# Kernel optimization log

Hardware: AMD Instinct MI355X
Metric: run time of the kernel (lower is better)

The kernel has to match this reference:

```python
"""Hybrid parallel-head-group backbone for a diffusion / flow-matching generator over latent tokens.

Inputs:  x (BATCH, SEQ, D_MODEL) noisy latent tokens on a GRID_W-wide grid, c (BATCH, D_MODEL) conditioning,
         ctx (BATCH, CTX_LEN, D_MODEL) context tokens (un-noised prefix), c_ctx (D_MODEL,) learned context modulation vector,
         plus stacked per-layer weights.
Output:  (BATCH, SEQ, D_MODEL) final-RMSNormed latent stream after DEPTH layers.
Each layer: adaLN-modulated RMSNorm -> single combined input projection -> four parallel head groups
(short gated conv | 2-D Fourier | windowed GQA with sink + context keys | chunked spatial-gating MLP)
-> concat -> output projection -> gated residual; then adaLN-modulated RMSNorm -> SwiGLU -> gated residual.
"""
import jax, jax.numpy as jnp
from jax import lax

D_MODEL = 2048
BATCH = 16
SEQ = 2048
DEPTH = 4

GRID_W = 64
CTX_LEN = 256
EPS = 1e-6
NEG = -1e30

MIX_WIDTH = D_MODEL
CONV_WIDTH = MIX_WIDTH // 4
FOURIER_WIDTH = MIX_WIDTH // 4
FOURIER_GROUPS = 4
HEAD_DIM = 64
ATTN_WIDTH = MIX_WIDTH // 4
ATTN_HEADS = ATTN_WIDTH // HEAD_DIM
ATTN_KV_HEADS = ATTN_HEADS // 4
KV_WIDTH = ATTN_KV_HEADS * HEAD_DIM
WINDOW = 128
BLOCK = 128
SCALE = HEAD_DIM ** -0.5
ROPE_THETA = 10000.0
MLP_WIDTH = MIX_WIDTH // 4
MLP_GROUPS = 4
CHUNK = 128
D_FF = -(-8 * D_MODEL // (3 * 256)) * 256

OFF_AX = 0
OFF_AB = OFF_AX + CONV_WIDTH
OFF_AC = OFF_AB + CONV_WIDTH
OFF_F = OFF_AC + CONV_WIDTH
OFF_Q = OFF_F + FOURIER_WIDTH
OFF_K = OFF_Q + ATTN_WIDTH
OFF_V = OFF_K + KV_WIDTH
OFF_U = OFF_V + KV_WIDTH
OFF_MV = OFF_U + MLP_WIDTH
N_PROJ = OFF_MV + MLP_WIDTH


def rmsnorm(x, g):
    xf = x.astype(jnp.float32)
    y = xf * lax.rsqrt(jnp.mean(xf * xf, axis=-1, keepdims=True) + EPS)
    return (y * g.astype(jnp.float32)).astype(x.dtype)


def short_conv(xt, gb, gc, w_conv):
    z = gc * xt
    zp = jnp.pad(z, ((0, 0), (1, 1), (0, 0)))
    y = zp[:, :-2] * w_conv[0] + zp[:, 1:-1] * w_conv[1] + zp[:, 2:] * w_conv[2]
    return gb * y


def fourier_mix(z):
    b, n_pos, _ = z.shape
    zg = z.reshape(b, n_pos, FOURIER_GROUPS, FOURIER_WIDTH // FOURIER_GROUPS).astype(jnp.float32)
    f = jnp.fft.fftn(zg, axes=(1, 3), norm='ortho')
    return jnp.real(f).astype(z.dtype).reshape(b, n_pos, FOURIER_WIDTH)


def axial_rope(t, row, col):
    half = HEAD_DIM // 2
    quarter = half // 2
    inv = ROPE_THETA ** (-jnp.arange(quarter, dtype=jnp.float32) / quarter)

    def rot(ta, pos):
        ang = pos.astype(jnp.float32)[:, None] * inv[None, :]
        cs = jnp.cos(ang)[None, :, None, :].astype(t.dtype)
        sn = jnp.sin(ang)[None, :, None, :].astype(t.dtype)
        t1, t2 = ta[..., :quarter], ta[..., quarter:]
        return jnp.concatenate([t1 * cs - t2 * sn, t2 * cs + t1 * sn], axis=-1)

    return jnp.concatenate([rot(t[..., :half], row), rot(t[..., half:], col)], axis=-1)


def latent_attention(q, k, v, kc, vc, sink):
    b, n_pos = q.shape[0], q.shape[1]
    n_blk = n_pos // BLOCK
    lc = kc.shape[1]
    grp = ATTN_HEADS // ATTN_KV_HEADS
    qb = q.reshape(b, n_blk, BLOCK, ATTN_KV_HEADS, grp, HEAD_DIM)

    def band(t):
        tp = jnp.pad(t, ((0, 0), (BLOCK, BLOCK), (0, 0), (0, 0)))
        tp = tp.reshape(b, n_blk + 2, BLOCK, ATTN_KV_HEADS, HEAD_DIM)
        return jnp.concatenate([tp[:, :-2], tp[:, 1:-1], tp[:, 2:]], axis=2)

    kb, vb = band(k), band(v)
    s_loc = jnp.einsum('bnqkgd,bnjkd->bnkgqj', qb, kb).astype(jnp.float32) * SCALE
    s_ctx = jnp.einsum('bnqkgd,bckd->bnkgqc', qb, kc).astype(jnp.float32) * SCALE
    blk = jnp.arange(n_blk)[:, None, None]
    qpos = blk * BLOCK + jnp.arange(BLOCK)[None, :, None]
    kpos = (blk - 1) * BLOCK + jnp.arange(3 * BLOCK)[None, None, :]
    valid = (jnp.abs(qpos - kpos) <= WINDOW) & (kpos >= 0) & (kpos < n_pos)
    s_loc = jnp.where(valid[None, :, None, None], s_loc, NEG)
    sk = jnp.broadcast_to(sink.astype(jnp.float32).reshape(ATTN_KV_HEADS, grp)[None, None, :, :, None, None],
                          s_loc.shape[:-1] + (1,))
    probs = jax.nn.softmax(jnp.concatenate([s_loc, s_ctx, sk], axis=-1), axis=-1).astype(v.dtype)
    o = (jnp.einsum('bnkgqj,bnjkd->bnqkgd', probs[..., :3 * BLOCK], vb)
         + jnp.einsum('bnkgqc,bckd->bnqkgd', probs[..., 3 * BLOCK:3 * BLOCK + lc], vc))
    return o.reshape(b, n_pos, ATTN_WIDTH)


def context_attention(qc, kc, vc, sink):
    b, lc = qc.shape[0], qc.shape[1]
    grp = ATTN_HEADS // ATTN_KV_HEADS
    qg = qc.reshape(b, lc, ATTN_KV_HEADS, grp, HEAD_DIM)
    s = jnp.einsum('bqkgd,bckd->bkgqc', qg, kc).astype(jnp.float32) * SCALE
    sk = jnp.broadcast_to(sink.astype(jnp.float32).reshape(ATTN_KV_HEADS, grp)[None, :, :, None, None],
                          s.shape[:-1] + (1,))
    probs = jax.nn.softmax(jnp.concatenate([s, sk], axis=-1), axis=-1).astype(vc.dtype)
    o = jnp.einsum('bkgqc,bckd->bqkgd', probs[..., :lc], vc)
    return o.reshape(b, lc, ATTN_WIDTH)


def chunk_mlp(u, v, w_s, b_s):
    b, n_pos, _ = u.shape
    n_chunk = n_pos // CHUNK
    cg = MLP_WIDTH // MLP_GROUPS
    vf = v.reshape(b, n_chunk, CHUNK, MLP_GROUPS, cg).astype(jnp.float32)
    mu = jnp.mean(vf, axis=-1, keepdims=True)
    var = jnp.mean(jnp.square(vf - mu), axis=-1, keepdims=True)
    vn = ((vf - mu) * lax.rsqrt(var + EPS)).astype(v.dtype)
    mixed = jnp.einsum('gpq,bnqgc->bnpgc', w_s, vn) + b_s.T[None, None, :, :, None]
    return (u.reshape(b, n_chunk, CHUNK, MLP_GROUPS, cg) * mixed).reshape(b, n_pos, MLP_WIDTH)


def split_kv(pkv):
    b, n_pos = pkv.shape[0], pkv.shape[1]
    k = pkv[..., :KV_WIDTH].reshape(b, n_pos, ATTN_KV_HEADS, HEAD_DIM)
    v = pkv[..., KV_WIDTH:].reshape(b, n_pos, ATTN_KV_HEADS, HEAD_DIM)
    return k, v


def token_mixers(p, kc, vc, w_conv, w_s, b_s, sink, pos):
    b, n_pos = p.shape[0], p.shape[1]
    ya = short_conv(p[..., OFF_AX:OFF_AB], p[..., OFF_AB:OFF_AC], p[..., OFF_AC:OFF_F], w_conv)
    yb = fourier_mix(p[..., OFF_F:OFF_Q])
    q = p[..., OFF_Q:OFF_K].reshape(b, n_pos, ATTN_HEADS, HEAD_DIM)
    if pos is None:
        yc = context_attention(q, kc, vc, sink)
    else:
        row, col = pos
        k, v = split_kv(p[..., OFF_K:OFF_U])
        yc = latent_attention(axial_rope(q, row, col), axial_rope(k, row, col), v, kc, vc, sink)
    yd = chunk_mlp(jax.nn.gelu(p[..., OFF_U:OFF_MV]), jax.nn.gelu(p[..., OFF_MV:N_PROJ]), w_s, b_s)
    return jnp.concatenate([ya, yb, yc, yd], axis=-1)


def swiglu(h, w_gate, w_up, w_down):
    return (jax.nn.silu(h @ w_gate) * (h @ w_up)) @ w_down


def setup_inputs(seed: int = 0) -> dict:
    key = jax.random.key(seed)
    ks = jax.random.split(key, 18)
    f32 = jnp.float32
    nrm = lambda k, shape, s: jax.random.normal(k, shape, f32) * s
    return {
        'x': nrm(ks[0], (BATCH, SEQ, D_MODEL), 1.0),
        'c': nrm(ks[1], (BATCH, D_MODEL), 1.0),
        'ctx': nrm(ks[2], (BATCH, CTX_LEN, D_MODEL), 1.0),
        'c_ctx': nrm(ks[3], (D_MODEL,), 1.0),
        'w_ada': nrm(ks[4], (DEPTH, D_MODEL, 6 * D_MODEL), 0.5 * D_MODEL ** -0.5),
        'b_ada': nrm(ks[5], (DEPTH, 6 * D_MODEL), 0.02),
        'g_norm1': 1.0 + nrm(ks[6], (DEPTH, D_MODEL), 0.02),
        'w_in': nrm(ks[7], (DEPTH, D_MODEL, N_PROJ), D_MODEL ** -0.5),
        'w_conv': nrm(ks[8], (DEPTH, 3, CONV_WIDTH), 3 ** -0.5),
        'sink': nrm(ks[9], (DEPTH, ATTN_HEADS), 0.5),
        'w_s': nrm(ks[10], (DEPTH, MLP_GROUPS, CHUNK, CHUNK), CHUNK ** -0.5),
        'b_s': 1.0 + nrm(ks[11], (DEPTH, MLP_GROUPS, CHUNK), 0.1),
        'w_out': nrm(ks[12], (DEPTH, MIX_WIDTH, D_MODEL), MIX_WIDTH ** -0.5),
        'g_norm2': 1.0 + nrm(ks[13], (DEPTH, D_MODEL), 0.02),
        'w_gate': nrm(ks[14], (DEPTH, D_MODEL, D_FF), D_MODEL ** -0.5),
        'w_up': nrm(ks[15], (DEPTH, D_MODEL, D_FF), D_MODEL ** -0.5),
        'w_down': nrm(ks[16], (DEPTH, D_FF, D_MODEL), D_FF ** -0.5),
        'g_final': 1.0 + nrm(ks[17], (D_MODEL,), 0.02),
    }


def reference(x, c, ctx, c_ctx, w_ada, b_ada, g_norm1, w_in, w_conv, sink, w_s, b_s, w_out, g_norm2,
              w_gate, w_up, w_down, g_final):
    n_pos = x.shape[1]
    ROWS = n_pos // GRID_W
    row = jnp.repeat(jnp.arange(ROWS, dtype=jnp.int32), GRID_W)
    col = jnp.tile(jnp.arange(GRID_W, dtype=jnp.int32), ROWS)
    silu_c = jax.nn.silu(c)
    silu_cc = jax.nn.silu(c_ctx)
    xc = ctx
    for l in range(DEPTH):
        last = l == DEPTH - 1
        mod = (silu_c @ w_ada[l] + b_ada[l])[:, None, :]
        mod_c = silu_cc @ w_ada[l] + b_ada[l]
        sh1, sc1, gt1, sh2, sc2, gt2 = jnp.split(mod, 6, axis=-1)
        csh1, csc1, cgt1, csh2, csc2, cgt2 = jnp.split(mod_c, 6, axis=-1)
        h = rmsnorm(x, g_norm1[l]) * (1 + sc1) + sh1
        hc = rmsnorm(xc, g_norm1[l]) * (1 + csc1) + csh1
        if last:
            kc, vc = split_kv(hc @ w_in[l][:, OFF_K:OFF_U])
        else:
            pc = hc @ w_in[l]
            kc, vc = split_kv(pc[..., OFF_K:OFF_U])
            yc_ctx = token_mixers(pc, kc, vc, w_conv[l], w_s[l], b_s[l], sink[l], None)
            xc_new = xc + cgt1 * (yc_ctx @ w_out[l])
            hc2 = rmsnorm(xc_new, g_norm2[l]) * (1 + csc2) + csh2
            xc_next = xc_new + cgt2 * swiglu(hc2, w_gate[l], w_up[l], w_down[l])
        p = h @ w_in[l]
        y = token_mixers(p, kc, vc, w_conv[l], w_s[l], b_s[l], sink[l], (row, col))
        x = x + gt1 * (y @ w_out[l])
        h2 = rmsnorm(x, g_norm2[l]) * (1 + sc2) + sh2
        x = x + gt2 * swiglu(h2, w_gate[l], w_up[l], w_down[l])
        if not last:
            xc = xc_next
    return rmsnorm(x, g_final)
```

## Files before the change

### kernel.hip

```cpp
#include <hip/hip_runtime.h>
#include <cstdio>
#include <cstdint>
namespace pg8 {
#define PG8_LAS __attribute__((address_space(3)))
typedef unsigned short bf16_t;
typedef short bf16x8 __attribute__((ext_vector_type(8)));
typedef float f32x4 __attribute__((ext_vector_type(4)));
typedef unsigned u32x4 __attribute__((ext_vector_type(4)));
constexpr int BM = 256, BK = 64, HALF = 128, HTB = HALF * BK * 2  , STAGE_BYTES = 8 * HTB, NXCD = 8, WGM = 8;

__host__ __device__ __forceinline__ int lds_byte(int r, int c) { const int st = (r >> 4) * 2 + (c >> 5), rr = r & 15, cc = c & 31, ob = rr * 64 + cc * 2; return st * 1024 + (ob ^ (((ob >> 9) & 1) << 5)); }
__host__ __device__ __forceinline__ void stage_rc(int b, int& R, int& C) { const int st = b / 1024, sb = b % 1024, swz = sb ^ (((sb >> 9) & 1) << 5); R = (st >> 1) * 16 + swz / 64; C = (st & 1) * 32 + (swz % 64) / 2; }
__host__ __device__ __forceinline__ int perm32(int rho) { const int n = rho >> 4, i = rho & 15; return 8 * (i >> 2) + 4 * n + (i & 3); }

struct Unit { int pm, pn; };
struct Gemm { const bf16_t* A; const bf16_t* Bt; int M, N, K, lda, ldb; };

struct StaticOrder {
    int nM, nN, nwg, G, c;
    __host__ __device__ void init(int M, int N, int G_, int c_) { nM = M / BM; nN = N / BM; nwg = nM * nN; G = G_; c = c_; }
    __host__ __device__ bool next(int i, Unit& u) const {
        const long L = (long)i * G + c; if (L >= nwg) return false;
        int wgid = (int)L; { const int q = nwg / NXCD, r = nwg % NXCD, xcd = wgid % NXCD, off = wgid / NXCD; wgid = (xcd < r ? xcd * (q + 1) : r * (q + 1) + (xcd - r) * q) + off; }
        const int nig = WGM * nN, gid = wgid / nig, fm = gid * WGM, gsz = (nM - fm) < WGM ? (nM - fm) : WGM;
        u.pm = fm + ((wgid % nig) % gsz); u.pn = (wgid % nig) / gsz; return true;
    }
    __device__ __forceinline__ void a_ready(const Unit&) const {}
    __device__ __forceinline__ void done(const Unit&) const {}
};

__device__ __forceinline__ unsigned cvt_pk_bf16(float lo, float hi) { unsigned r; asm volatile("v_cvt_pk_bf16_f32 %0, %1, %2" : "=v"(r) : "v"(lo), "v"(hi)); return r; }
typedef float f32x2 __attribute__((ext_vector_type(2)));
__device__ __forceinline__ float silu_f(float x) { return x * __builtin_amdgcn_rcpf(1.0f + __expf(-x)); }
struct EpiP {
    static constexpr bool PERM = true, AFTER_DRAIN = false;
    bf16_t* O; int ldc;
    __device__ __forceinline__ void operator()(const f32x4 (&acc)[2][2][4][2], const Unit& u, int wr, int wc, int fr, int fq) const {
        const int row0 = u.pm * BM + wr * 64 + fr, col0 = u.pn * BM + wc * 32 + 8 * fq;
#pragma unroll
        for (int ai = 0; ai < 2; ++ai)
#pragma unroll
            for (int m = 0; m < 4; ++m) { bf16_t* rowp = O + (size_t)(row0 + ai * HALF + m * 16) * ldc + col0;
#pragma unroll
                for (int bj = 0; bj < 2; ++bj) { const f32x4 v0 = acc[ai][bj][m][0], v1 = acc[ai][bj][m][1];
                    u32x4 w; w.x = cvt_pk_bf16(v0[0], v0[1]); w.y = cvt_pk_bf16(v0[2], v0[3]); w.z = cvt_pk_bf16(v1[0], v1[1]); w.w = cvt_pk_bf16(v1[2], v1[3]);
                    *(u32x4*)(rowp + bj * HALF) = w; } }
    }
};
struct EpiRes {
    static constexpr bool PERM = false, AFTER_DRAIN = false;
    float* X; const float* modl; int goff;
    __device__ __forceinline__ void operator()(const f32x4 (&acc)[2][2][4][2], const Unit& u, int wr, int wc, int fr, int fq) const {
        const int b = u.pm < 128 ? (u.pm >> 3) : 16;
        const float* gate = modl + (size_t)b * 12288 + goff;
        const int row0 = u.pm * BM + wr * 64 + fr, col0 = u.pn * BM + wc * 32 + 4 * fq;
        f32x4 gv[2][2];
#pragma unroll
        for (int bj = 0; bj < 2; ++bj)
#pragma unroll
            for (int n = 0; n < 2; ++n) gv[bj][n] = *(const f32x4*)(gate + col0 + bj * HALF + n * 16);
#pragma unroll
        for (int ai = 0; ai < 2; ++ai)
#pragma unroll
            for (int m = 0; m < 4; ++m) { float* rowp = X + (size_t)(row0 + ai * HALF + m * 16) * 2048 + col0;
#pragma unroll
                for (int bj = 0; bj < 2; ++bj)
#pragma unroll
                    for (int n = 0; n < 2; ++n) { f32x4 v = *(const f32x4*)(rowp + bj * HALF + n * 16); v = v + gv[bj][n] * acc[ai][bj][m][n]; *(f32x4*)(rowp + bj * HALF + n * 16) = v; } }
    }
};
struct EpiGU {
    static constexpr bool PERM = true, AFTER_DRAIN = false;
    bf16_t* O;
    __device__ __forceinline__ void operator()(const f32x4 (&acc)[2][2][4][2], const Unit& u, int wr, int wc, int fr, int fq) const {
        const int row0 = u.pm * BM + wr * 64 + fr, col0 = u.pn * HALF + wc * 32 + 8 * fq;
#pragma unroll
        for (int ai = 0; ai < 2; ++ai)
#pragma unroll
            for (int m = 0; m < 4; ++m) { bf16_t* rowp = O + (size_t)(row0 + ai * HALF + m * 16) * 5632 + col0;
                const f32x4 g0 = acc[ai][0][m][0], g1 = acc[ai][0][m][1], u0 = acc[ai][1][m][0], u1 = acc[ai][1][m][1];
                u32x4 w;
                w.x = cvt_pk_bf16(silu_f(g0[0]) * u0[0], silu_f(g0[1]) * u0[1]); w.y = cvt_pk_bf16(silu_f(g0[2]) * u0[2], silu_f(g0[3]) * u0[3]);
                w.z = cvt_pk_bf16(silu_f(g1[0]) * u1[0], silu_f(g1[1]) * u1[1]); w.w = cvt_pk_bf16(silu_f(g1[2]) * u1[2], silu_f(g1[3]) * u1[3]);
// ... 175 lines not shown
constexpr size_t WS_WDN = WS_WGU + (size_t)DEPTH * NGU * D * 2;
constexpr size_t WS_MOD = WS_WDN + (size_t)DEPTH * D * DFF * 2;
constexpr size_t WS_MODP = al256(WS_MOD + (size_t)DEPTH * 17 * MODW * 4);
constexpr size_t WS_XS = al256(WS_MODP + (size_t)DEPTH * 8 * 17 * MODW * 4);
constexpr size_t WS_H = WS_XS + (size_t)MT * D * 4;
constexpr size_t WS_P = WS_H + (size_t)MT * D * 2;
constexpr size_t WS_Y = WS_P + (size_t)MT * NPROJ * 2;
constexpr size_t WS_HF = WS_P;
constexpr size_t WS_TT = WS_Y + (size_t)MT * D * 2;
static_assert(WS_HF + (size_t)MT * DFF * 2 <= WS_TT, "hf overlay");
constexpr size_t WS_TTC = WS_TT + (size_t)NBATCH * 512 * 4096 * 2;
constexpr size_t WS_DFTN = WS_TTC + (size_t)NBATCH * 512 * 512 * 2;
constexpr size_t WS_DFTC = WS_DFTN + (size_t)2048 * 4096 * 2;
constexpr size_t WS_ROPE = WS_DFTC + (size_t)256 * 512 * 2;
constexpr size_t WS_CSBD = WS_ROPE + (size_t)2048 * 32 * 8;
constexpr size_t WS_END = WS_CSBD + (size_t)1024 * 512 * 2;
constexpr int CW_BAR = 4096;

constexpr int LDS_BYTES = 147456;
constexpr int LDSCTL_OFF = 146432, MISC_OFF = LDSCTL_OFF;

#define LDS_WAIT() asm volatile("s_waitcnt lgkmcnt(0)" ::: "memory")
__device__ __forceinline__ float bf2f(unsigned b) { return __uint_as_float(b << 16); }
__device__ __forceinline__ unsigned f2bf(float f) { unsigned u = __float_as_uint(f); return (u + 0x7fffu + ((u >> 16) & 1u)) >> 16; }
__device__ __forceinline__ unsigned pk2(float lo, float hi) { return f2bf(lo) | (f2bf(hi) << 16); }
__device__ __forceinline__ void unpack8(const u32x4 w, float* o) {
    o[0] = __uint_as_float(w.x << 16); o[1] = __uint_as_float(w.x & 0xffff0000u); o[2] = __uint_as_float(w.y << 16); o[3] = __uint_as_float(w.y & 0xffff0000u);
    o[4] = __uint_as_float(w.z << 16); o[5] = __uint_as_float(w.z & 0xffff0000u); o[6] = __uint_as_float(w.w << 16); o[7] = __uint_as_float(w.w & 0xffff0000u);
}
__device__ __forceinline__ float wave_sum(float v) {
#pragma unroll
// ... 138 lines not shown
    for (size_t i = gtid; i < (size_t)256 * 512 / 8; i += NT) {
        const int k = (int)(i >> 6), n0 = (int)(i & 63) * 8; float v[8];
#pragma unroll
        for (int e = 0; e < 8; ++e) { const int np = n0 + e, n = np & 255, j = (k * n) & 255; const float x = (float)j * (1.0f / 128.0f); v[e] = np < 256 ? cospif(x) : -sinpif(x); }
        u32x4 o; o.x = pk2(v[0], v[1]); o.y = pk2(v[2], v[3]); o.z = pk2(v[4], v[5]); o.w = pk2(v[6], v[7]);
        *(u32x4*)(DFTC + i * 8) = o;
    }
    for (size_t i = gtid; i < (size_t)2048 * 32; i += NT) {
        const int pos = (int)(i >> 5), ii = (int)(i & 31), half = ii >> 4, fi = ii & 15;
        const float inv = exp2f(-(float)fi * (13.287712379549449f / 16.0f));
        const float ang = (float)(half ? (pos & 63) : (pos >> 6)) * inv;
        const float xr = ang * 0.3183098861837907f;
        ROPE[i] = (f32x2){cospif(xr), sinpif(xr)};
    }
}
__device__ __forceinline__ void p0_xs_init(const float* x, const float* ctx, float* xs, size_t gtid, size_t NT) {
    const size_t nl = (size_t)ML * D / 4, nt = (size_t)MT * D / 4;
    for (size_t i = gtid; i < nt; i += NT) { const f32x4 v = i < nl ? ((const f32x4*)x)[i] : ((const f32x4*)ctx)[i - nl]; ((f32x4*)xs)[i] = v; }
}
__device__ __forceinline__ void p1_mod(const float* __restrict__ modp, const float* __restrict__ b_ada, float* __restrict__ mod, size_t gtid, size_t NT) {
    for (size_t i = gtid; i < (size_t)DEPTH * 17 * MODW; i += NT) {
        const int l = (int)(i / (17 * MODW)), rn = (int)(i % (17 * MODW)), n = rn % MODW;
        float s = b_ada[l * MODW + n];
#pragma unroll
        for (int ks = 0; ks < 8; ++ks) s += modp[(size_t)(l * 8 + ks) * 17 * MODW + rn];
        mod[i] = s;
    }
}
__device__ __forceinline__ void norm_mod_rows(const float* __restrict__ xs, const float* __restrict__ gvec, const float* __restrict__ modl, int shoff, int scoff, bf16_t* __restrict__ H, int nrows, int gw, int NGW, int lane) {
    for (int row = gw; row < nrows; row += NGW) {
        const int b = row < ML ? (row >> 11) : 16;
        const f32x4* xr = (const f32x4*)(xs + (size_t)row * D) + lane;
        f32x4 v[8]; float ss = 0.f;
#pragma unroll
        for (int j = 0; j < 8; ++j) { v[j] = xr[64 * j]; ss += (v[j].x * v[j].x + v[j].y * v[j].y) + (v[j].z * v[j].z + v[j].w * v[j].w); }
        const float rstd = 1.0f / sqrtf(wave_sum(ss) * (1.0f / D) + EPS);
        const float* mrow = modl + (size_t)b * MODW;
#pragma unroll
        for (int j = 0; j < 8; ++j) { const int col = 4 * lane + 256 * j;
            const f32x4 g4 = *(const f32x4*)(gvec + col), sc4 = *(const f32x4*)(mrow + scoff + col), sh4 = *(const f32x4*)(mrow + shoff + col);
            const f32x4 o = (v[j] * rstd) * g4 * (sc4 + 1.0f) + sh4;
            u32x2 w; w.x = pk2(o.x, o.y); w.y = pk2(o.z, o.w);
            *(u32x2*)(H + (size_t)row * D + col) = w; }
    }
}
__device__ __forceinline__ void final_norm_rows(const float* __restrict__ xs, const float* __restrict__ gvec, float* __restrict__ out, int gw, int NGW, int lane) {
    for (int row = gw; row < ML; row += NGW) {
        const f32x4* xr = (const f32x4*)(xs + (size_t)row * D) + lane;
        f32x4 v[8]; float ss = 0.f;
#pragma unroll
        for (int j = 0; j < 8; ++j) { v[j] = xr[64 * j]; ss += (v[j].x * v[j].x + v[j].y * v[j].y) + (v[j].z * v[j].z + v[j].w * v[j].w); }
        const float rstd = 1.0f / sqrtf(wave_sum(ss) * (1.0f / D) + EPS);
#pragma unroll
        for (int j = 0; j < 8; ++j) { const int col = 4 * lane + 256 * j; const f32x4 g4 = *(const f32x4*)(gvec + col);
            *(f32x4*)(out + (size_t)row * D + col) = (v[j] * rstd) * g4; }
    }
}
__device__ __forceinline__ void mix_conv(const bf16_t* __restrict__ P, const float* __restrict__ wc  , bf16_t* __restrict__ Y, size_t gtid, size_t NT) {
    for (size_t it = gtid; it < (size_t)MT * 64; it += NT) {
        const int row = (int)(it >> 6), c0 = (int)(it & 63) * 8;
        int n, L; if (row < ML) { n = row & 2047; L = 2048; } else { n = (row - ML) & 255; L = 256; }
        const bf16_t* pr = P + (size_t)row * NPROJ;
        float xc[8], gc[8], gb[8], zp[8], zn[8], t0[8], t1[8];
        unpack8(*(const u32x4*)(pr + OFF_AX + c0), xc); unpack8(*(const u32x4*)(pr + OFF_AC + c0), gc); unpack8(*(const u32x4*)(pr + OFF_AB + c0), gb);
        if (n > 0) { unpack8(*(const u32x4*)(pr - NPROJ + OFF_AX + c0), t0); unpack8(*(const u32x4*)(pr - NPROJ + OFF_AC + c0), t1);
#pragma unroll
            for (int e = 0; e < 8; ++e) zp[e] = t0[e] * t1[e]; }
        else {
#pragma unroll
            for (int e = 0; e < 8; ++e) zp[e] = 0.f; }
        if (n < L - 1) { unpack8(*(const u32x4*)(pr + NPROJ + OFF_AX + c0), t0); unpack8(*(const u32x4*)(pr + NPROJ + OFF_AC + c0), t1);
#pragma unroll
            for (int e = 0; e < 8; ++e) zn[e] = t0[e] * t1[e]; }
        else {
// ... 102 lines not shown
                for (int db = 0; db < 4; ++db) { O[qblk][db] = O[qblk][db] * sc; O[qblk][db] = __builtin_amdgcn_mfma_f32_16x16x32_bf16(Vf[db], Pf, O[qblk][db], 0, 0, 0); }
            }
        }
    }
#pragma unroll
    for (int qblk = 0; qblk < 4; ++qblk) {
        float l = lsum[qblk]; l += __shfl_xor(l, 16); l += __shfl_xor(l, 32);
        const float rl = 1.0f / l;
        const int qpos = p0 + qblk * 16 + fr;
        const size_t rowq = isctx ? (size_t)ML + b * 256 + qpos : (size_t)b * 2048 + qpos;
        bf16_t* yp = Y + rowq * D + 1024 + h * 64 + 4 * fq;
#pragma unroll
        for (int db = 0; db < 4; ++db) { const f32x4 o = O[qblk][db] * rl; u32x2 w; w.x = pk2(o[0], o[1]); w.y = pk2(o[2], o[3]); *(u32x2*)(yp + 16 * db) = w; }
    }
}
__device__ __forceinline__ void mix_attn(const bf16_t* P, bf16_t* Y, const f32x2* rope, const float* sinkl, LAS unsigned char* lds, int vcu, int G, int tid) {
    for (int it = vcu; it < 512 + 64; it += G) {
        if (it < 512) { const int b = it >> 5, kvh = (it >> 4) & 1, qb = it & 15; attn_item(P, Y, rope, sinkl, b, kvh, qb, false, lds, tid); }
        else { const int r = it - 512, b = r >> 2, kvh = (r >> 1) & 1, qb = r & 1; attn_item(P, Y, rope, sinkl, b, kvh, qb, true, lds, tid); }
    }
    __syncthreads();
}
__device__ __forceinline__ void mix_mlp(const bf16_t* __restrict__ P, const float* __restrict__ w_s  , const float* __restrict__ b_s  , bf16_t* __restrict__ Y, LAS unsigned char* lds, int vcu, int G, int tid) {
    LAS float* vn = (LAS float*)lds; LAS float* wsm = vn + 128 * 128;
    for (int it = vcu; it < (MT / 128) * 4; it += G) {
        const int ch = it >> 2, g = it & 3; const size_t row0 = (size_t)ch * 128;
        __syncthreads();
        for (int i = tid; i < 128 * 128; i += NTHREADS) wsm[(i >> 7) * 129 + (i & 127)] = w_s[g * 16384 + i];
        const int p = tid >> 2, cp = tid & 3;
        const bf16_t* pr = P + (row0 + p) * NPROJ;
        { float vv[32];
#pragma unroll
          for (int j = 0; j < 4; ++j) unpack8(*(const u32x4*)(pr + OFF_MV + g * 128 + cp * 32 + 8 * j), vv + 8 * j);
          float s = 0.f;
#pragma unroll
          for (int i = 0; i < 32; ++i) { vv[i] = gelu_tanh(vv[i]); s += vv[i]; }
          s += __shfl_xor(s, 1); s += __shfl_xor(s, 2);
          const float mean = s * (1.0f / 128.0f); float qq = 0.f;
#pragma unroll
          for (int i = 0; i < 32; ++i) { vv[i] -= mean; qq += vv[i] * vv[i]; }
// ... 11 lines not shown
        const float bias = b_s[g * 128 + p];
        float uu[32];
#pragma unroll
        for (int j = 0; j < 4; ++j) unpack8(*(const u32x4*)(pr + OFF_U + g * 128 + cp * 32 + 8 * j), uu + 8 * j);
        bf16_t* yp = Y + (row0 + p) * D + 1536 + g * 128 + cp * 32;
#pragma unroll
        for (int i = 0; i < 32; i += 8) { float o[8];
#pragma unroll
            for (int e = 0; e < 8; ++e) o[e] = gelu_tanh(uu[i + e]) * (acc[i + e] + bias);
            u32x4 w; w.x = pk2(o[0], o[1]); w.y = pk2(o[2], o[3]); w.z = pk2(o[4], o[5]); w.w = pk2(o[6], o[7]);
            *(u32x4*)(yp + i) = w; }
    }
    __syncthreads();
}
constexpr int PH_LAYER0 = 2, PH_PER_LAYER = 8, PH_FINAL = PH_LAYER0 + DEPTH * PH_PER_LAYER, NPH = PH_FINAL + 1;
#ifndef MK_ONE_LAUNCH
#define MK_ONE_LAUNCH 1
#endif
struct Args { const float* in[18]; float* out; unsigned char* ws; int ph_lo, ph_hi, use_bar, pad; };
__global__ void __launch_bounds__(NTHREADS, 2) fwd(Args a) {
    extern __shared__ __attribute__((aligned(16))) unsigned char lds_raw[];
    LAS unsigned char* lds = (LAS unsigned char*)lds_raw;
    volatile LAS unsigned* MISC = (volatile LAS unsigned*)(lds + MISC_OFF);
    const int G = gridDim.x, bx = blockIdx.x, vcu = (G % 8 == 0) ? (bx % 8) * (G / 8) + bx / 8 : bx;
    const int NGW = G * NWAVES; const size_t NT = (size_t)G * NTHREADS;
#define TID_VARS int tid = threadIdx.x; asm volatile("" : "+v"(tid)); const int lane = tid & 63, wave = __builtin_amdgcn_readfirstlane(tid >> 6), gw = vcu * NWAVES + wave; const size_t gtid = (size_t)vcu * NTHREADS + tid; (void)lane; (void)gw; (void)gtid
    unsigned char* ws = a.ws;
    unsigned* ctl = (unsigned*)(ws + WS_CTL);
    for (int u = threadIdx.x; u < (LDS_BYTES - LDSCTL_OFF) / 4; u += NTHREADS) ((LAS unsigned*)(lds + LDSCTL_OFF))[u] = 0u;
    __syncthreads();
    XcdBarrier bar; bar.bar = ctl + CW_BAR; bar.x = 0; bar.st = nullptr;
    if (a.use_bar) bar = xcd_barrier_post(ctl + CW_BAR, MISC + 8);
    const int lo = a.ph_lo, hi = a.ph_hi;
#define IN(k) (lo <= (k) && (k) < hi)
#define SEAM(k) do { if (IN(k) && IN((k) + 1)) xcd_barrier(bar); } while (0)
    const float* x = a.in[0]; const float* cvec = a.in[1]; const float* ctx = a.in[2]; const float* c_ctx = a.in[3]; const float* w_ada = a.in[4]; const float* b_ada = a.in[5];
    const float* g_norm1 = a.in[6]; const float* w_in = a.in[7]; const float* w_conv = a.in[8]; const float* sink = a.in[9]; const float* w_s = a.in[10]; const float* b_s = a.in[11];
    const float* w_out = a.in[12]; const float* g_norm2 = a.in[13]; const float* w_gate = a.in[14]; const float* w_up = a.in[15]; const float* w_down = a.in[16]; const float* g_final = a.in[17];
    bf16_t* WIN = (bf16_t*)(ws + WS_WIN); bf16_t* WOUT = (bf16_t*)(ws + WS_WOUT); bf16_t* WGU = (bf16_t*)(ws + WS_WGU); bf16_t* WDN = (bf16_t*)(ws + WS_WDN);
    float* MOD = (float*)(ws + WS_MOD); float* MODP = (float*)(ws + WS_MODP); float* XS = (float*)(ws + WS_XS);
    bf16_t* H = (bf16_t*)(ws + WS_H); bf16_t* P = (bf16_t*)(ws + WS_P); bf16_t* Y = (bf16_t*)(ws + WS_Y); bf16_t* HF = (bf16_t*)(ws + WS_HF);
    bf16_t* TT = (bf16_t*)(ws + WS_TT); bf16_t* TTC = (bf16_t*)(ws + WS_TTC); bf16_t* DFTN = (bf16_t*)(ws + WS_DFTN); bf16_t* DFTC = (bf16_t*)(ws + WS_DFTC);
    f32x2* ROPE = (f32x2*)(ws + WS_ROPE); bf16_t* CSBD = (bf16_t*)(ws + WS_CSBD);

    if (IN(0)) { TID_VARS;
        LAS float* scr = (LAS float*)(lds + wave * 17408);
        p0_modp(cvec, c_ctx, w_ada, MODP, scr, gw, NGW, lane);
        p0_transposes(w_in, w_out, w_gate, w_up, w_down, WIN, WOUT, WGU, WDN, scr, gw, NGW, lane);
        p0_tables(DFTN, DFTC, CSBD, ROPE, gtid, NT);
        p0_xs_init(x, ctx, XS, gtid, NT);
        SEAM(0);
    }
    if (IN(1)) { TID_VARS; p1_mod(MODP, b_ada, MOD, gtid, NT); SEAM(1); }

    for (int l = 0; l < DEPTH; ++l) {
        const int pb = PH_LAYER0 + l * PH_PER_LAYER;
        const float* modl = MOD + (size_t)l * 17 * MODW;
        if (IN(pb + 0)) { TID_VARS; norm_mod_rows(XS, g_norm1 + l * D, modl, 0, D, H, MT, gw, NGW, lane); SEAM(pb + 0); }
        if (IN(pb + 1)) {
            pg8::Gemm g{H, WIN + (size_t)l * NPROJ * D, MT, NPROJ, D, D, D}; pg8::StaticOrder S; S.init(MT, NPROJ, G, bx);
            pg8::EpiP E{P, NPROJ};
            pg8::gemm_phase<pg8::EpiP, pg8::StaticOrder, true, true>(lds, g, S, E);
            SEAM(pb + 1);
        }
        if (IN(pb + 2)) {
            { pg8::Gemm g{CSBD, P + OFF_F, 1024, MT, 512, 512, NPROJ}; pg8::StaticOrder S; S.init(1024, MT, G, bx);
              pg8::EpiFour1 E{TT, TTC};
              pg8::gemm_phase<pg8::EpiFour1, pg8::StaticOrder, true, true>(lds, g, S, E); }
            TID_VARS;
            mix_conv(P, w_conv + (size_t)l * 3 * 512, Y, gtid, NT);
            mix_attn(P, Y, ROPE, sink + l * 8, lds, vcu, G, tid);
            mix_mlp(P, w_s + (size_t)l * 4 * 128 * 128, b_s + (size_t)l * 4 * 128, Y, lds, vcu, G, tid);
            SEAM(pb + 2);
        }
        if (IN(pb + 3)) {
            { pg8::Gemm g{DFTN, TT, 2048, 8192, 4096, 4096, 4096}; pg8::StaticOrder S; S.init(2048, 8192, G, bx);
              pg8::EpiFour E{Y, 1.0f / 512.0f, 0, 2048};
              pg8::gemm_phase<pg8::EpiFour, pg8::StaticOrder, true, true>(lds, g, S, E); }
            { pg8::Gemm g{DFTC, TTC, 256, 8192, 512, 512, 512}; pg8::StaticOrder S; S.init(256, 8192, G, bx);
              pg8::EpiFour E{Y, 0.005524271728019903f  , ML, 256};
              pg8::gemm_phase<pg8::EpiFour, pg8::StaticOrder, true, true>(lds, g, S, E); }
            SEAM(pb + 3);
        }
        if (IN(pb + 4)) {
            pg8::Gemm g{Y, WOUT + (size_t)l * D * D, MT, D, D, D, D}; pg8::StaticOrder S; S.init(MT, D, G, bx);
            pg8::EpiRes E{XS, modl, 2 * D};
            pg8::gemm_phase<pg8::EpiRes, pg8::StaticOrder, true, true>(lds, g, S, E);
            SEAM(pb + 4);
        }
        if (IN(pb + 5)) { TID_VARS; norm_mod_rows(XS, g_norm2 + l * D, modl, 3 * D, 4 * D, H, MT, gw, NGW, lane); SEAM(pb + 5); }
        if (IN(pb + 6)) {
            pg8::Gemm g{H, WGU + (size_t)l * NGU * D, MT, NGU, D, D, D}; pg8::StaticOrder S; S.init(MT, NGU, G, bx);
            pg8::EpiGU E{HF};
            pg8::gemm_phase<pg8::EpiGU, pg8::StaticOrder, true, true>(lds, g, S, E);
            SEAM(pb + 6);
        }
        if (IN(pb + 7)) {
            pg8::Gemm g{HF, WDN + (size_t)l * D * DFF, MT, D, DFF, DFF, DFF}; pg8::StaticOrder S; S.init(MT, D, G, bx);
            pg8::EpiRes E{XS, modl, 5 * D};
            pg8::gemm_phase<pg8::EpiRes, pg8::StaticOrder, true, true>(lds, g, S, E);
            SEAM(pb + 7);
        }
    }
    if (IN(PH_FINAL)) { TID_VARS; final_norm_rows(XS, g_final, a.out, gw, NGW, lane); }
#undef IN
#undef SEAM
}

extern "C" void kernel_launch(void* const* d_in, const int* in_sizes, int n_in, void* d_out, int out_size, void* d_ws, size_t ws_size, hipStream_t stream) {
    static int grid = 0;
    if (grid == 0) {
        if (n_in != 18 || in_sizes[0] != ML * D || out_size != ML * D || ws_size < WS_END) { fprintf(stderr, "kernel_launch: unexpected shapes: n_in %d in0 %d out %d ws %zu (need %zu)\n", n_in, n_in > 0 ? in_sizes[0] : -1, out_size, ws_size, (size_t)WS_END); grid = -1; return; }
        int dev = 0, cus = 0, per_cu = 0;
        if (hipGetDevice(&dev) != hipSuccess || hipDeviceGetAttribute(&cus, hipDeviceAttributeMultiprocessorCount, dev) != hipSuccess) { fprintf(stderr, "kernel_launch: device query failed\n"); grid = -1; return; }
        if (hipFuncSetAttribute((const void*)fwd, hipFuncAttributeMaxDynamicSharedMemorySize, LDS_BYTES) != hipSuccess) { fprintf(stderr, "kernel_launch: hipFuncSetAttribute failed\n"); grid = -1; return; }
        if (hipOccupancyMaxActiveBlocksPerMultiprocessor(&per_cu, (const void*)fwd, NTHREADS, LDS_BYTES) != hipSuccess || per_cu < 1) fprintf(stderr, "kernel_launch: note: occupancy query reports %d workgroups per CU\n", per_cu);
        (void)hipGetLastError();
        grid = cus;
    }
// ... 15 lines not shown
```

Before: 15.93 ms.

## Defer residual adds into norm phases and skip context work in last layer

Residual GEMM epilogues now write a gated bf16 delta buffer instead of doing a read-modify-write on the fp32 residual stream. The following norm phase fuses the residual add, RMSNorm and modulation, processing two rows per wave with cached modulation vectors, and the separate x/ctx copy into the residual buffer is removed. In the last layer, context-row GEMMs, attention items and the context Fourier GEMM are skipped, keeping only the 16 K/V tiles the latent attention needs. This cuts fp32 traffic and wasted context compute, but the deltas are now rounded to bf16 and a probe duplication macro is added.

```diff
diff --git a/kernel.hip b/kernel.hip
--- a/kernel.hip
+++ b/kernel.hip
@@ -29,6 +29,14 @@
     __device__ __forceinline__ void done(const Unit&) const {}
 };
 
+struct OrderIn : StaticOrder {
+    int extra;
+    __host__ __device__ bool next(int i, Unit& u) const {
+        const long L = (long)i * G + c; if (L < nwg) return StaticOrder::next(i, u);
+        const long j = L - nwg; if (j >= extra) return false;
+        u.pm = 128 + (int)j; u.pn = 10; return true;
+    }
+};
 __device__ __forceinline__ unsigned cvt_pk_bf16(float lo, float hi) { unsigned r; asm volatile("v_cvt_pk_bf16_f32 %0, %1, %2" : "=v"(r) : "v"(lo), "v"(hi)); return r; }
 typedef float f32x2 __attribute__((ext_vector_type(2)));
 __device__ __forceinline__ float silu_f(float x) { return x * __builtin_amdgcn_rcpf(1.0f + __expf(-x)); }
@@ -47,26 +55,26 @@
                     *(u32x4*)(rowp + bj * HALF) = w; } }
     }
 };
-struct EpiRes {
-    static constexpr bool PERM = false, AFTER_DRAIN = false;
-    float* X; const float* modl; int goff;
+struct EpiDelta {
+    static constexpr bool PERM = true, AFTER_DRAIN = false;
+    bf16_t* O; const float* modl; int goff;
     __device__ __forceinline__ void operator()(const f32x4 (&acc)[2][2][4][2], const Unit& u, int wr, int wc, int fr, int fq) const {
         const int b = u.pm < 128 ? (u.pm >> 3) : 16;
         const float* gate = modl + (size_t)b * 12288 + goff;
-        const int row0 = u.pm * BM + wr * 64 + fr, col0 = u.pn * BM + wc * 32 + 4 * fq;
+        const int row0 = u.pm * BM + wr * 64 + fr, col0 = u.pn * BM + wc * 32 + 8 * fq;
         f32x4 gv[2][2];
 #pragma unroll
         for (int bj = 0; bj < 2; ++bj)
 #pragma unroll
-            for (int n = 0; n < 2; ++n) gv[bj][n] = *(const f32x4*)(gate + col0 + bj * HALF + n * 16);
+            for (int n = 0; n < 2; ++n) gv[bj][n] = *(const f32x4*)(gate + col0 + bj * HALF + 4 * n);
 #pragma unroll
         for (int ai = 0; ai < 2; ++ai)
 #pragma unroll
-            for (int m = 0; m < 4; ++m) { float* rowp = X + (size_t)(row0 + ai * HALF + m * 16) * 2048 + col0;
-#pragma unroll
-                for (int bj = 0; bj < 2; ++bj)
-#pragma unroll
-                    for (int n = 0; n < 2; ++n) { f32x4 v = *(const f32x4*)(rowp + bj * HALF + n * 16); v = v + gv[bj][n] * acc[ai][bj][m][n]; *(f32x4*)(rowp + bj * HALF + n * 16) = v; } }
+            for (int m = 0; m < 4; ++m) { bf16_t* rowp = O + (size_t)(row0 + ai * HALF + m * 16) * 2048 + col0;
+#pragma unroll
+                for (int bj = 0; bj < 2; ++bj) { const f32x4 v0 = acc[ai][bj][m][0] * gv[bj][0], v1 = acc[ai][bj][m][1] * gv[bj][1];
+                    u32x4 w; w.x = cvt_pk_bf16(v0[0], v0[1]); w.y = cvt_pk_bf16(v0[2], v0[3]); w.z = cvt_pk_bf16(v1[0], v1[1]); w.w = cvt_pk_bf16(v1[2], v1[3]);
+                    *(u32x4*)(rowp + bj * HALF) = w; } }
     }
 };
 struct EpiGU {
@@ -272,7 +280,8 @@
 constexpr size_t WS_DFTC = WS_DFTN + (size_t)2048 * 4096 * 2;
 constexpr size_t WS_ROPE = WS_DFTC + (size_t)256 * 512 * 2;
 constexpr size_t WS_CSBD = WS_ROPE + (size_t)2048 * 32 * 8;
-constexpr size_t WS_END = WS_CSBD + (size_t)1024 * 512 * 2;
+constexpr size_t WS_DL = WS_CSBD + (size_t)1024 * 512 * 2;
+constexpr size_t WS_END = WS_DL + (size_t)MT * D * 2;
 constexpr int CW_BAR = 4096;
 
 constexpr int LDS_BYTES = 147456;
@@ -441,10 +450,6 @@
         ROPE[i] = (f32x2){cospif(xr), sinpif(xr)};
     }
 }
-__device__ __forceinline__ void p0_xs_init(const float* x, const float* ctx, float* xs, size_t gtid, size_t NT) {
-    const size_t nl = (size_t)ML * D / 4, nt = (size_t)MT * D / 4;
-    for (size_t i = gtid; i < nt; i += NT) { const f32x4 v = i < nl ? ((const f32x4*)x)[i] : ((const f32x4*)ctx)[i - nl]; ((f32x4*)xs)[i] = v; }
-}
 __device__ __forceinline__ void p1_mod(const float* __restrict__ modp, const float* __restrict__ b_ada, float* __restrict__ mod, size_t gtid, size_t NT) {
     for (size_t i = gtid; i < (size_t)DEPTH * 17 * MODW; i += NT) {
         const int l = (int)(i / (17 * MODW)), rn = (int)(i % (17 * MODW)), n = rn % MODW;
@@ -454,37 +459,65 @@
         mod[i] = s;
     }
 }
-__device__ __forceinline__ void norm_mod_rows(const float* __restrict__ xs, const float* __restrict__ gvec, const float* __restrict__ modl, int shoff, int scoff, bf16_t* __restrict__ H, int nrows, int gw, int NGW, int lane) {
-    for (int row = gw; row < nrows; row += NGW) {
-        const int b = row < ML ? (row >> 11) : 16;
-        const f32x4* xr = (const f32x4*)(xs + (size_t)row * D) + lane;
-        f32x4 v[8]; float ss = 0.f;
-#pragma unroll
-        for (int j = 0; j < 8; ++j) { v[j] = xr[64 * j]; ss += (v[j].x * v[j].x + v[j].y * v[j].y) + (v[j].z * v[j].z + v[j].w * v[j].w); }
+template <bool HAS_DELTA, bool WRITE_X>
+__device__ __forceinline__ void resnorm_rows(const float* __restrict__ xlat, const float* __restrict__ xctx, const bf16_t* __restrict__ DL, float* __restrict__ xout, const float* __restrict__ gvec,
+                                             const float* __restrict__ modl, int shoff, int scoff, bf16_t* __restrict__ H, int nrows, int gw, int NGW, int lane) {
+    const int rpw = (nrows + NGW - 1) / NGW, r0 = gw * rpw, r1 = (r0 + rpw < nrows) ? r0 + rpw : nrows;
+    int bcur = -1; f32x4 gm[8], sh[8];
+    for (int row = r0; row < r1; ) {
+        const int b = row < ML ? (row >> 11) : 16, bn = (row + 1) < ML ? ((row + 1) >> 11) : 16;
+        const bool two = (row + 1 < r1) && (bn == b) && ((row + 1 == ML) == false);
+        if (b != bcur) { bcur = b; const float* mrow = modl + (size_t)b * MODW;
+#pragma unroll
+            for (int j = 0; j < 8; ++j) { const int col = 4 * lane + 256 * j; gm[j] = *(const f32x4*)(gvec + col) * (*(const f32x4*)(mrow + scoff + col) + 1.0f); sh[j] = *(const f32x4*)(mrow + shoff + col); } }
+        const float* xa = (row < ML ? xlat + (size_t)row * D : xctx + (size_t)(row - ML) * D) + 4 * lane;
+        const float* xb = two ? xa + D : xa;
+        f32x4 va[8], vb[8];
+#pragma unroll
+        for (int j = 0; j < 8; ++j) { va[j] = *(const f32x4*)(xa + 256 * j); vb[j] = *(const f32x4*)(xb + 256 * j); }
+        if (HAS_DELTA) { const bf16_t* da = DL + (size_t)row * D + 4 * lane; const bf16_t* db = two ? da + D : da; u32x2 wa[8], wb[8];
+#pragma unroll
+            for (int j = 0; j < 8; ++j) { wa[j] = *(const u32x2*)(da + 256 * j); wb[j] = *(const u32x2*)(db + 256 * j); }
+#pragma unroll
+            for (int j = 0; j < 8; ++j) { va[j] = va[j] + (f32x4){__uint_as_float(wa[j].x << 16), __uint_as_float(wa[j].x & 0xffff0000u), __uint_as_float(wa[j].y << 16), __uint_as_float(wa[j].y & 0xffff0000u)};
+                                          vb[j] = vb[j] + (f32x4){__uint_as_float(wb[j].x << 16), __uint_as_float(wb[j].x & 0xffff0000u), __uint_as_float(wb[j].y << 16), __uint_as_float(wb[j].y & 0xffff0000u)}; } }
+        float sa = 0.f, sb = 0.f;
+#pragma unroll
+        for (int j = 0; j < 8; ++j) { sa += (va[j].x * va[j].x + va[j].y * va[j].y) + (va[j].z * va[j].z + va[j].w * va[j].w); sb += (vb[j].x * vb[j].x + vb[j].y * vb[j].y) + (vb[j].z * vb[j].z + vb[j].w * vb[j].w); }
+#pragma unroll
+        for (int o = 1; o < 64; o <<= 1) { sa += __shfl_xor(sa, o); sb += __shfl_xor(sb, o); }
+        const float ra = 1.0f / sqrtf(sa * (1.0f / D) + EPS), rb = 1.0f / sqrtf(sb * (1.0f / D) + EPS);
+        if (WRITE_X) { float* oa = xout + (size_t)row * D + 4 * lane;
+#pragma unroll
+            for (int j = 0; j < 8; ++j) { *(f32x4*)(oa + 256 * j) = va[j]; if (two) *(f32x4*)(oa + D + 256 * j) = vb[j]; } }
+        bf16_t* ha = H + (size_t)row * D + 4 * lane;
+#pragma unroll
+        for (int j = 0; j < 8; ++j) { const f32x4 oa = (va[j] * ra) * gm[j] + sh[j], ob = (vb[j] * rb) * gm[j] + sh[j];
+            u32x2 w; w.x = pk2(oa.x, oa.y); w.y = pk2(oa.z, oa.w); *(u32x2*)(ha + 256 * j) = w;
+            if (two) { u32x2 w2; w2.x = pk2(ob.x, ob.y); w2.y = pk2(ob.z, ob.w); *(u32x2*)(ha + D + 256 * j) = w2; } }
+        row += two ? 2 : 1;
+    }
+}
+__device__ __forceinline__ void final_rows(const float* __restrict__ xs, const bf16_t* __restrict__ DL, const float* __restrict__ gvec, float* __restrict__ out, int gw, int NGW, int lane) {
+    const int rpw = (ML + NGW - 1) / NGW, r0 = gw * rpw, r1 = (r0 + rpw < ML) ? r0 + rpw : ML;
+    f32x4 g4[8];
+#pragma unroll
+    for (int j = 0; j < 8; ++j) g4[j] = *(const f32x4*)(gvec + 4 * lane + 256 * j);
+    for (int row = r0; row < r1; ++row) {
+        const float* xa = xs + (size_t)row * D + 4 * lane; const bf16_t* da = DL + (size_t)row * D + 4 * lane;
+        f32x4 v[8]; u32x2 w[8]; float ss = 0.f;
+#pragma unroll
+        for (int j = 0; j < 8; ++j) { v[j] = *(const f32x4*)(xa + 256 * j); w[j] = *(const u32x2*)(da + 256 * j); }
+#pragma unroll
+        for (int j = 0; j < 8; ++j) { v[j] = v[j] + (f32x4){__uint_as_float(w[j].x << 16), __uint_as_float(w[j].x & 0xffff0000u), __uint_as_float(w[j].y << 16), __uint_as_float(w[j].y & 0xffff0000u)};
+            ss += (v[j].x * v[j].x + v[j].y * v[j].y) + (v[j].z * v[j].z + v[j].w * v[j].w); }
         const float rstd = 1.0f / sqrtf(wave_sum(ss) * (1.0f / D) + EPS);
-        const float* mrow = modl + (size_t)b * MODW;
-#pragma unroll
-        for (int j = 0; j < 8; ++j) { const int col = 4 * lane + 256 * j;
-            const f32x4 g4 = *(const f32x4*)(gvec + col), sc4 = *(const f32x4*)(mrow + scoff + col), sh4 = *(const f32x4*)(mrow + shoff + col);
-            const f32x4 o = (v[j] * rstd) * g4 * (sc4 + 1.0f) + sh4;
-            u32x2 w; w.x = pk2(o.x, o.y); w.y = pk2(o.z, o.w);
-            *(u32x2*)(H + (size_t)row * D + col) = w; }
-    }
-}
-__device__ __forceinline__ void final_norm_rows(const float* __restrict__ xs, const float* __restrict__ gvec, float* __restrict__ out, int gw, int NGW, int lane) {
-    for (int row = gw; row < ML; row += NGW) {
-        const f32x4* xr = (const f32x4*)(xs + (size_t)row * D) + lane;
-        f32x4 v[8]; float ss = 0.f;
-#pragma unroll
-        for (int j = 0; j < 8; ++j) { v[j] = xr[64 * j]; ss += (v[j].x * v[j].x + v[j].y * v[j].y) + (v[j].z * v[j].z + v[j].w * v[j].w); }
-        const float rstd = 1.0f / sqrtf(wave_sum(ss) * (1.0f / D) + EPS);
-#pragma unroll
-        for (int j = 0; j < 8; ++j) { const int col = 4 * lane + 256 * j; const f32x4 g4 = *(const f32x4*)(gvec + col);
-            *(f32x4*)(out + (size_t)row * D + col) = (v[j] * rstd) * g4; }
-    }
-}
-__device__ __forceinline__ void mix_conv(const bf16_t* __restrict__ P, const float* __restrict__ wc  , bf16_t* __restrict__ Y, size_t gtid, size_t NT) {
-    for (size_t it = gtid; it < (size_t)MT * 64; it += NT) {
+#pragma unroll
+        for (int j = 0; j < 8; ++j) *(f32x4*)(out + (size_t)row * D + 4 * lane + 256 * j) = (v[j] * rstd) * g4[j];
+    }
+}
+__device__ __forceinline__ void mix_conv(const bf16_t* __restrict__ P, const float* __restrict__ wc  , bf16_t* __restrict__ Y, int nrows, size_t gtid, size_t NT) {
+    for (size_t it = gtid; it < (size_t)nrows * 64; it += NT) {
         const int row = (int)(it >> 6), c0 = (int)(it & 63) * 8;
         int n, L; if (row < ML) { n = row & 2047; L = 2048; } else { n = (row - ML) & 255; L = 256; }
         const bf16_t* pr = P + (size_t)row * NPROJ;
@@ -617,16 +650,16 @@
         for (int db = 0; db < 4; ++db) { const f32x4 o = O[qblk][db] * rl; u32x2 w; w.x = pk2(o[0], o[1]); w.y = pk2(o[2], o[3]); *(u32x2*)(yp + 16 * db) = w; }
     }
 }
-__device__ __forceinline__ void mix_attn(const bf16_t* P, bf16_t* Y, const f32x2* rope, const float* sinkl, LAS unsigned char* lds, int vcu, int G, int tid) {
-    for (int it = vcu; it < 512 + 64; it += G) {
+__device__ __forceinline__ void mix_attn(const bf16_t* P, bf16_t* Y, const f32x2* rope, const float* sinkl, int nitems, LAS unsigned char* lds, int vcu, int G, int tid) {
+    for (int it = vcu; it < nitems; it += G) {
         if (it < 512) { const int b = it >> 5, kvh = (it >> 4) & 1, qb = it & 15; attn_item(P, Y, rope, sinkl, b, kvh, qb, false, lds, tid); }
         else { const int r = it - 512, b = r >> 2, kvh = (r >> 1) & 1, qb = r & 1; attn_item(P, Y, rope, sinkl, b, kvh, qb, true, lds, tid); }
     }
     __syncthreads();
 }
-__device__ __forceinline__ void mix_mlp(const bf16_t* __restrict__ P, const float* __restrict__ w_s  , const float* __restrict__ b_s  , bf16_t* __restrict__ Y, LAS unsigned char* lds, int vcu, int G, int tid) {
+__device__ __forceinline__ void mix_mlp(const bf16_t* __restrict__ P, const float* __restrict__ w_s  , const float* __restrict__ b_s  , bf16_t* __restrict__ Y, int nrows, LAS unsigned char* lds, int vcu, int G, int tid) {
     LAS float* vn = (LAS float*)lds; LAS float* wsm = vn + 128 * 128;
-    for (int it = vcu; it < (MT / 128) * 4; it += G) {
+    for (int it = vcu; it < (nrows / 128) * 4; it += G) {
         const int ch = it >> 2, g = it & 3; const size_t row0 = (size_t)ch * 128;
         __syncthreads();
         for (int i = tid; i < 128 * 128; i += NTHREADS) wsm[(i >> 7) * 129 + (i & 127)] = w_s[g * 16384 + i];
@@ -668,6 +701,9 @@
     __syncthreads();
 }
 constexpr int PH_LAYER0 = 2, PH_PER_LAYER = 8, PH_FINAL = PH_LAYER0 + DEPTH * PH_PER_LAYER, NPH = PH_FINAL + 1;
+#ifndef PROBE_DUP
+#define PROBE_DUP 0
+#endif
 #ifndef MK_ONE_LAUNCH
 #define MK_ONE_LAUNCH 1
 #endif
@@ -688,6 +724,8 @@
     const int lo = a.ph_lo, hi = a.ph_hi;
 #define IN(k) (lo <= (k) && (k) < hi)
 #define SEAM(k) do { if (IN(k) && IN((k) + 1)) xcd_barrier(bar); } while (0)
+#define REP(bit) for (int rep_ = 0; rep_ < (((PROBE_DUP) >> (bit)) & 1) + 1; ++rep_)
+#define REPBAR() do { if (rep_ == 0 && a.use_bar && PROBE_DUP) xcd_barrier(bar); } while (0)
     const float* x = a.in[0]; const float* cvec = a.in[1]; const float* ctx = a.in[2]; const float* c_ctx = a.in[3]; const float* w_ada = a.in[4]; const float* b_ada = a.in[5];
     const float* g_norm1 = a.in[6]; const float* w_in = a.in[7]; const float* w_conv = a.in[8]; const float* sink = a.in[9]; const float* w_s = a.in[10]; const float* b_s = a.in[11];
     const float* w_out = a.in[12]; const float* g_norm2 = a.in[13]; const float* w_gate = a.in[14]; const float* w_up = a.in[15]; const float* w_down = a.in[16]; const float* g_final = a.in[17];
@@ -695,68 +733,81 @@
     float* MOD = (float*)(ws + WS_MOD); float* MODP = (float*)(ws + WS_MODP); float* XS = (float*)(ws + WS_XS);
     bf16_t* H = (bf16_t*)(ws + WS_H); bf16_t* P = (bf16_t*)(ws + WS_P); bf16_t* Y = (bf16_t*)(ws + WS_Y); bf16_t* HF = (bf16_t*)(ws + WS_HF);
     bf16_t* TT = (bf16_t*)(ws + WS_TT); bf16_t* TTC = (bf16_t*)(ws + WS_TTC); bf16_t* DFTN = (bf16_t*)(ws + WS_DFTN); bf16_t* DFTC = (bf16_t*)(ws + WS_DFTC);
-    f32x2* ROPE = (f32x2*)(ws + WS_ROPE); bf16_t* CSBD = (bf16_t*)(ws + WS_CSBD);
-
+    f32x2* ROPE = (f32x2*)(ws + WS_ROPE); bf16_t* CSBD = (bf16_t*)(ws + WS_CSBD); bf16_t* DL = (bf16_t*)(ws + WS_DL);
+
+    REP(8) { if (rep_) xcd_barrier(bar);
     if (IN(0)) { TID_VARS;
         LAS float* scr = (LAS float*)(lds + wave * 17408);
         p0_modp(cvec, c_ctx, w_ada, MODP, scr, gw, NGW, lane);
         p0_transposes(w_in, w_out, w_gate, w_up, w_down, WIN, WOUT, WGU, WDN, scr, gw, NGW, lane);
         p0_tables(DFTN, DFTC, CSBD, ROPE, gtid, NT);
-        p0_xs_init(x, ctx, XS, gtid, NT);
         SEAM(0);
     }
-    if (IN(1)) { TID_VARS; p1_mod(MODP, b_ada, MOD, gtid, NT); SEAM(1); }
+    if (IN(1)) { TID_VARS; p1_mod(MODP, b_ada, MOD, gtid, NT); SEAM(1); } }
 
     for (int l = 0; l < DEPTH; ++l) {
         const int pb = PH_LAYER0 + l * PH_PER_LAYER;
         const float* modl = MOD + (size_t)l * 17 * MODW;
-        if (IN(pb + 0)) { TID_VARS; norm_mod_rows(XS, g_norm1 + l * D, modl, 0, D, H, MT, gw, NGW, lane); SEAM(pb + 0); }
+        const bool lastl = (l == DEPTH - 1);
+        const int Mrows = lastl ? ML : MT;
+        if (IN(pb + 0)) { TID_VARS;
+            if (l == 0) resnorm_rows<false, false>(x, ctx, nullptr, nullptr, g_norm1, modl, 0, D, H, MT, gw, NGW, lane);
+            else resnorm_rows<true, true>(XS, XS + (size_t)ML * D, DL, XS, g_norm1 + l * D, modl, 0, D, H, MT, gw, NGW, lane);
+            SEAM(pb + 0); }
+        REP(1) { if (rep_) xcd_barrier(bar);
         if (IN(pb + 1)) {
-            pg8::Gemm g{H, WIN + (size_t)l * NPROJ * D, MT, NPROJ, D, D, D}; pg8::StaticOrder S; S.init(MT, NPROJ, G, bx);
+            pg8::Gemm g{H, WIN + (size_t)l * NPROJ * D, Mrows, NPROJ, D, D, D}; pg8::OrderIn S; S.init(Mrows, NPROJ, G, bx); S.extra = lastl ? 16 : 0;
             pg8::EpiP E{P, NPROJ};
-            pg8::gemm_phase<pg8::EpiP, pg8::StaticOrder, true, true>(lds, g, S, E);
+            pg8::gemm_phase<pg8::EpiP, pg8::OrderIn, true, true>(lds, g, S, E);
             SEAM(pb + 1);
-        }
+        } }
+        REP(2) { if (rep_) xcd_barrier(bar);
         if (IN(pb + 2)) {
-            { pg8::Gemm g{CSBD, P + OFF_F, 1024, MT, 512, 512, NPROJ}; pg8::StaticOrder S; S.init(1024, MT, G, bx);
+            { pg8::Gemm g{CSBD, P + OFF_F, 1024, Mrows, 512, 512, NPROJ}; pg8::StaticOrder S; S.init(1024, Mrows, G, bx);
               pg8::EpiFour1 E{TT, TTC};
               pg8::gemm_phase<pg8::EpiFour1, pg8::StaticOrder, true, true>(lds, g, S, E); }
             TID_VARS;
-            mix_conv(P, w_conv + (size_t)l * 3 * 512, Y, gtid, NT);
-            mix_attn(P, Y, ROPE, sink + l * 8, lds, vcu, G, tid);
-            mix_mlp(P, w_s + (size_t)l * 4 * 128 * 128, b_s + (size_t)l * 4 * 128, Y, lds, vcu, G, tid);
+            mix_conv(P, w_conv + (size_t)l * 3 * 512, Y, Mrows, gtid, NT);
+            mix_attn(P, Y, ROPE, sink + l * 8, lastl ? 512 : 576, lds, vcu, G, tid);
+            mix_mlp(P, w_s + (size_t)l * 4 * 128 * 128, b_s + (size_t)l * 4 * 128, Y, Mrows, lds, vcu, G, tid);
             SEAM(pb + 2);
-        }
+        } }
+        REP(3) { if (rep_) xcd_barrier(bar);
         if (IN(pb + 3)) {
             { pg8::Gemm g{DFTN, TT, 2048, 8192, 4096, 4096, 4096}; pg8::StaticOrder S; S.init(2048, 8192, G, bx);
               pg8::EpiFour E{Y, 1.0f / 512.0f, 0, 2048};
               pg8::gemm_phase<pg8::EpiFour, pg8::StaticOrder, true, true>(lds, g, S, E); }
-            { pg8::Gemm g{DFTC, TTC, 256, 8192, 512, 512, 512}; pg8::StaticOrder S; S.init(256, 8192, G, bx);
+            if (!lastl) { pg8::Gemm g{DFTC, TTC, 256, 8192, 512, 512, 512}; pg8::StaticOrder S; S.init(256, 8192, G, bx);
               pg8::EpiFour E{Y, 0.005524271728019903f  , ML, 256};
               pg8::gemm_phase<pg8::EpiFour, pg8::StaticOrder, true, true>(lds, g, S, E); }
             SEAM(pb + 3);
-        }
+        } }
+        REP(4) { if (rep_) xcd_barrier(bar);
         if (IN(pb + 4)) {
-            pg8::Gemm g{Y, WOUT + (size_t)l * D * D, MT, D, D, D, D}; pg8::StaticOrder S; S.init(MT, D, G, bx);
-            pg8::EpiRes E{XS, modl, 2 * D};
-            pg8::gemm_phase<pg8::EpiRes, pg8::StaticOrder, true, true>(lds, g, S, E);
+            pg8::Gemm g{Y, WOUT + (size_t)l * D * D, Mrows, D, D, D, D}; pg8::StaticOrder S; S.init(Mrows, D, G, bx);
+            pg8::EpiDelta E{DL, modl, 2 * D};
+            pg8::gemm_phase<pg8::EpiDelta, pg8::StaticOrder, true, true>(lds, g, S, E);
             SEAM(pb + 4);
-        }
-        if (IN(pb + 5)) { TID_VARS; norm_mod_rows(XS, g_norm2 + l * D, modl, 3 * D, 4 * D, H, MT, gw, NGW, lane); SEAM(pb + 5); }
+        } }
+        if (IN(pb + 5)) { TID_VARS;
+            resnorm_rows<true, true>(l == 0 ? x : XS, l == 0 ? ctx : XS + (size_t)ML * D, DL, XS, g_norm2 + l * D, modl, 3 * D, 4 * D, H, Mrows, gw, NGW, lane);
+            SEAM(pb + 5); }
+        REP(6) { if (rep_) xcd_barrier(bar);
         if (IN(pb + 6)) {
-            pg8::Gemm g{H, WGU + (size_t)l * NGU * D, MT, NGU, D, D, D}; pg8::StaticOrder S; S.init(MT, NGU, G, bx);
+            pg8::Gemm g{H, WGU + (size_t)l * NGU * D, Mrows, NGU, D, D, D}; pg8::StaticOrder S; S.init(Mrows, NGU, G, bx);
             pg8::EpiGU E{HF};
             pg8::gemm_phase<pg8::EpiGU, pg8::StaticOrder, true, true>(lds, g, S, E);
             SEAM(pb + 6);
-        }
+        } }
+        REP(7) { if (rep_) xcd_barrier(bar);
         if (IN(pb + 7)) {
-            pg8::Gemm g{HF, WDN + (size_t)l * D * DFF, MT, D, DFF, DFF, DFF}; pg8::StaticOrder S; S.init(MT, D, G, bx);
-            pg8::EpiRes E{XS, modl, 5 * D};
-            pg8::gemm_phase<pg8::EpiRes, pg8::StaticOrder, true, true>(lds, g, S, E);
+            pg8::Gemm g{HF, WDN + (size_t)l * D * DFF, Mrows, D, DFF, DFF, DFF}; pg8::StaticOrder S; S.init(Mrows, D, G, bx);
+            pg8::EpiDelta E{DL, modl, 5 * D};
+            pg8::gemm_phase<pg8::EpiDelta, pg8::StaticOrder, true, true>(lds, g, S, E);
             SEAM(pb + 7);
-        }
-    }
-    if (IN(PH_FINAL)) { TID_VARS; final_norm_rows(XS, g_final, a.out, gw, NGW, lane); }
+        } }
+    }
+    if (IN(PH_FINAL)) { TID_VARS; final_rows(XS, DL, g_final, a.out, gw, NGW, lane); }
 #undef IN
 #undef SEAM
 }
```

Result: faster. 15.09 ms (-5.3%).
